# Kernel optimization log

Measured on AMD Instinct MI355X. Metric: run time of the kernel, lower is better.

Reference implementation:

```python
import math
import jax
import jax.numpy as jnp
from jax import lax

D_MODEL = 1024
BATCH = 2
SEQ = 8192
DEPTH = 2

GRID_W = 64
CTX_LEN = 256

F32 = jnp.float32
NORM_EPS = 1e-6

DN_ALPHA = (2.0 * DEPTH) ** 0.25
DN_BETA = (8.0 * DEPTH) ** -0.25

MLA_HEADS = 8
MLA_NOPE = 64
MLA_ROPE = 32
MLA_V = 64
MLA_Q_LORA = 384
MLA_KV_LORA = 256
MLA_SCALE = (MLA_NOPE + MLA_ROPE) ** -0.5
ROPE_BASE = 10000.0
Q_BLOCK = 128

S5_WIDTH = 512
S5_GROUP = 16
S5_GROUPS = S5_WIDTH // S5_GROUP
S5_STATE = 64
S5_DT_MIN = 1e-3
S5_DT_MAX = 1e-1

EVEN_IN = MLA_Q_LORA + MLA_KV_LORA + MLA_ROPE + S5_WIDTH
EVEN_MIX = MLA_HEADS * MLA_V + S5_WIDTH

HG_HEADS = 8
HG_DK = 128
HG_DV = D_MODEL // HG_HEADS
HG_WIDTH = HG_HEADS * HG_DK
HG_VWIDTH = HG_HEADS * HG_DV
HG_IN = 3 * HG_WIDTH + 2 * HG_VWIDTH
HG_CHUNK = 64

FFN_HIDDEN = 2816
CONV_WIDTH = 3

N_EVEN = (DEPTH + 1) // 2
N_ODD = DEPTH // 2


def _layer_norm(x, g, b):
    xf = x.astype(F32)
    mu = jnp.mean(xf, -1, keepdims=True)
    var = jnp.mean(jnp.square(xf - mu), -1, keepdims=True)
    y = (xf - mu) * lax.rsqrt(var + NORM_EPS)
    return (y * g.astype(F32) + b.astype(F32)).astype(x.dtype)


def _rms_norm(x, g):
    xf = x.astype(F32)
    y = xf * lax.rsqrt(jnp.mean(jnp.square(xf), -1, keepdims=True) + NORM_EPS)
    return (y * g.astype(F32)).astype(x.dtype)


def _axial_rope_tables(length):
    rows = length // GRID_W
    row = jnp.repeat(jnp.arange(rows, dtype=F32), GRID_W)
    col = jnp.tile(jnp.arange(GRID_W, dtype=F32), rows)
    n_freq = MLA_ROPE // 4
    inv = ROPE_BASE ** (-jnp.arange(n_freq, dtype=F32) / n_freq)
    ar = row[:, None] * inv
    ac = col[:, None] * inv
    ang = jnp.concatenate([ar, ar, ac, ac], axis=-1)
    return jnp.cos(ang), jnp.sin(ang)


def _rope(x, cos, sin):
    xs = x.reshape(x.shape[:-1] + (2, 2, MLA_ROPE // 4))
    rot = jnp.stack([-xs[..., 1, :], xs[..., 0, :]], axis=-2).reshape(x.shape)
    return (x * cos + rot * sin).astype(x.dtype)


def _mla_qkv(cq, ckv, kr, q_norm, w_uq, kv_norm, w_ukv, rope):
    b, l = cq.shape[:2]
    q = (_rms_norm(cq, q_norm) @ w_uq).reshape(b, l, MLA_HEADS, MLA_NOPE + MLA_ROPE)
    kv = (_rms_norm(ckv, kv_norm) @ w_ukv).reshape(b, l, MLA_HEADS, MLA_NOPE + MLA_V)
    q_nope, q_rope = q[..., :MLA_NOPE], q[..., MLA_NOPE:]
    k_nope, v = kv[..., :MLA_NOPE], kv[..., MLA_NOPE:]
    if rope is not None:
        cos, sin = rope
        q_rope = _rope(q_rope, cos[:, None], sin[:, None])
        kr = _rope(kr, cos, sin)
    q = jnp.concatenate([q_nope, q_rope], -1)
    k = jnp.concatenate([k_nope, jnp.broadcast_to(kr[:, :, None, :], (b, l, MLA_HEADS, MLA_ROPE))], -1)
    return q, k, v


def _softmax_attend(q, k, v):
    s = jnp.einsum('bqhd,bkhd->bhqk', q, k, preferred_element_type=F32) * MLA_SCALE
    p = jax.nn.softmax(s, axis=-1).astype(v.dtype)
    return jnp.einsum('bhqk,bkhd->bqhd', p, v)


def _blocked_attend(q, k, v):
    b, l, h, d = q.shape
    qb = q.reshape(b, l // Q_BLOCK, Q_BLOCK, h, d).transpose(1, 0, 2, 3, 4)
    ob = lax.map(lambda qq: _softmax_attend(qq, k, v), qb)
    return ob.transpose(1, 0, 2, 3, 4).reshape(b, l, h, v.shape[-1])


def _s5_discretize(lam_re, lam_im, log_dt, b_re, b_im):
    lam_re, lam_im = lam_re.astype(F32), lam_im.astype(F32)
    dt = jnp.exp(log_dt.astype(F32))[:, None]
    mag = jnp.exp(lam_re * dt)
    lb_re = mag * jnp.cos(lam_im * dt)
    lb_im = mag * jnp.sin(lam_im * dt)
    den = lam_re * lam_re + lam_im * lam_im
    nr = lb_re - 1.0
    fr = (nr * lam_re + lb_im * lam_im) / den
    fi = (lb_im * lam_re - nr * lam_im) / den
    b_re, b_im = b_re.astype(F32), b_im.astype(F32)
    bb_re = fr[..., None] * b_re - fi[..., None] * b_im
    bb_im = fr[..., None] * b_im + fi[..., None] * b_re
    return lb_re, lb_im, bb_re, bb_im


def _s5_combine(e1, e2):
    a1r, a1i, b1r, b1i = e1
    a2r, a2i, b2r, b2i = e2
    return (a2r * a1r - a2i * a1i,
            a2r * a1i + a2i * a1r,
            a2r * b1r - a2i * b1i + b2r,
            a2r * b1i + a2i * b1r + b2i)


def _s5_states(u, lb_re, lb_im, bb_re, bb_im, h0):
    x_re = jnp.einsum('blgp,gnp->blgn', u, bb_re)
    x_im = jnp.einsum('blgp,gnp->blgn', u, bb_im)
    if h0 is not None:
        h_re, h_im = h0
        x_re = x_re.at[:, 0].add(lb_re * h_re - lb_im * h_im)
        x_im = x_im.at[:, 0].add(lb_re * h_im + lb_im * h_re)
    a_re = jnp.broadcast_to(lb_re, x_re.shape)
    a_im = jnp.broadcast_to(lb_im, x_im.shape)
    _, _, s_re, s_im = lax.associative_scan(_s5_combine, (a_re, a_im, x_re, x_im), axis=1)
    return s_re, s_im


def _s5_bidirectional(u, disc, c_re, c_im, h0s, need_out):
    y = None
    finals = []
    for d in range(2):
        ud = u if d == 0 else jnp.flip(u, 1)
        s_re, s_im = _s5_states(ud, *disc[d], None if h0s is None else h0s[d])
        finals.append((s_re[:, -1], s_im[:, -1]))
        if need_out:
            yd = (jnp.einsum('blgn,gpn->blgp', s_re, c_re[d].astype(F32))
                  - jnp.einsum('blgn,gpn->blgp', s_im, c_im[d].astype(F32)))
            yd = yd if d == 0 else jnp.flip(yd, 1)
            y = yd if y is None else y + yd
    return y, finals


def _even_mixer(u_ctx, u_lat, w_in, q_norm, w_uq, kv_norm, w_ukv, lam_re, lam_im, log_dt,
                b_re, b_im, c_re, c_im, d_skip, w_glu, w_out, need_ctx):
    cuts = [MLA_Q_LORA, MLA_Q_LORA + MLA_KV_LORA, MLA_Q_LORA + MLA_KV_LORA + MLA_ROPE]
    cq_c, ckv_c, kr_c, s_c = jnp.split(u_ctx @ w_in, cuts, axis=-1)
    cq_l, ckv_l, kr_l, s_l = jnp.split(u_lat @ w_in, cuts, axis=-1)
    b, l = u_lat.shape[:2]
    lc = u_ctx.shape[1]
    rope = _axial_rope_tables(l)
    q_c, k_c, v_c = _mla_qkv(cq_c, ckv_c, kr_c, q_norm, w_uq, kv_norm, w_ukv, None)
    q_l, k_l, v_l = _mla_qkv(cq_l, ckv_l, kr_l, q_norm, w_uq, kv_norm, w_ukv, rope)
    k_all = jnp.concatenate([k_c, k_l], axis=1)
    v_all = jnp.concatenate([v_c, v_l], axis=1)
    att_l = _blocked_attend(q_l, k_all, v_all).reshape(b, l, MLA_HEADS * MLA_V)
    disc = [_s5_discretize(lam_re[d], lam_im[d], log_dt[d], b_re[d], b_im[d]) for d in range(2)]
    us_c = s_c.astype(F32).reshape(b, lc, S5_GROUPS, S5_GROUP)
    us_l = s_l.astype(F32).reshape(b, l, S5_GROUPS, S5_GROUP)
    ys_c, fin_c = _s5_bidirectional(us_c, disc, c_re, c_im, None, need_ctx)
    ys_l, _ = _s5_bidirectional(us_l, disc, c_re, c_im, fin_c, True)
    d_g = d_skip.astype(F32).reshape(S5_GROUPS, S5_GROUP)

    def s5_out(y, us):
        z = (y + d_g * us).reshape(us.shape[0], us.shape[1], S5_WIDTH)
        z = jax.nn.gelu(z).astype(u_lat.dtype)
        return z * jax.nn.sigmoid(z @ w_glu)

    y_lat = jnp.concatenate([att_l, s5_out(ys_l, us_l)], -1) @ w_out
    y_ctx = None
    if need_ctx:
        att_c = _softmax_attend(q_c, k_c, v_c).reshape(b, lc, MLA_HEADS * MLA_V)
        y_ctx = jnp.concatenate([att_c, s5_out(ys_c, us_c)], -1) @ w_out
    return y_ctx, y_lat


def _hgrn_chunk_scan(q, k, v, logf, s0):
    b, l, h, _ = q.shape
    nc = l // HG_CHUNK

    def to_chunks(t):
        return t.reshape(b, nc, HG_CHUNK, h, t.shape[-1]).transpose(1, 0, 3, 2, 4)

    tri = jnp.tril(jnp.ones((HG_CHUNK, HG_CHUNK), dtype=bool))[:, :, None]

    def step(state, xs):
        qc, kc, vc, gc = xs
        cum = jnp.cumsum(gc, axis=-2)
        last = cum[..., -1:, :]
        dec = jnp.exp(jnp.where(tri, cum[..., :, None, :] - cum[..., None, :, :], -jnp.inf))
        scores = jnp.einsum('bhtk,bhsk,bhtsk->bhts', qc, kc, dec)
        o = (jnp.einsum('bhts,bhsv->bhtv', scores, vc)
             + jnp.einsum('bhtk,bhkv->bhtv', qc * jnp.exp(cum), state))
        state = (jnp.exp(last)[..., 0, :, None] * state
                 + jnp.einsum('bhsk,bhsv->bhkv', kc * jnp.exp(last - cum), vc))
        return state, o

    s_fin, o = lax.scan(step, s0, (to_chunks(q), to_chunks(k), to_chunks(v), to_chunks(logf)))
    o = o.transpose(1, 0, 3, 2, 4).reshape(b, l, h, v.shape[-1])
    return o, s_fin


def _hgrn_final_state(k, v, logf):
    tail = jnp.flip(jnp.cumsum(jnp.flip(logf, 1), axis=1), 1) - logf
    return jnp.einsum('blhk,blhv->bhkv', k * jnp.exp(tail), v)


def _odd_mixer(u_ctx, u_lat, w_in, lb, norm_g, w_out, need_ctx):
    cuts = [HG_WIDTH, 2 * HG_WIDTH, 3 * HG_WIDTH, 3 * HG_WIDTH + HG_VWIDTH]

    def prep(u):
        bb, ll = u.shape[:2]
        q, ff, fb, i, g = jnp.split(u @ w_in, cuts, axis=-1)
        heads = lambda t: t.astype(F32).reshape(bb, ll, HG_HEADS, -1)
        dirs = []
        for d, fpre in enumerate((ff, fb)):
            lbd = lb[d].reshape(HG_HEADS, HG_DK)
            f = lbd + (1.0 - lbd) * jax.nn.sigmoid(heads(fpre))
            dirs.append((1.0 - f, jnp.log(f)))
        return heads(q), heads(i), g, dirs

    q_c, v_c, g_c, dirs_c = prep(u_ctx)
    q_l, v_l, g_l, dirs_l = prep(u_lat)
    ident = lambda t: t
    flip = lambda t: jnp.flip(t, 1)
    o_c = None
    o_l = None
    for d in range(2):
        fl = ident if d == 0 else flip
        k_c, lf_c = dirs_c[d]
        k_l, lf_l = dirs_l[d]
        if need_ctx:
            s0 = jnp.zeros((u_ctx.shape[0], HG_HEADS, HG_DK, HG_DV), F32)
            oc, s_c = _hgrn_chunk_scan(fl(q_c), fl(k_c), fl(v_c), fl(lf_c), s0)
# ... rest of the reference not shown
```

## Files before the change

kernel.hip:

```cpp
#include <hip/hip_runtime.h>
#include <cstdio>
#include <cstdint>
#include <cmath>
namespace pg8 {
#define PG8_LAS __attribute__((address_space(3)))
typedef unsigned short bf16_t;
typedef short bf16x8 __attribute__((ext_vector_type(8)));
typedef float f32x4 __attribute__((ext_vector_type(4)));
typedef unsigned u32x4 __attribute__((ext_vector_type(4)));
constexpr int BM = 256, BK = 64, HALF = 128, HTB = HALF * BK * 2  , STAGE_BYTES = 8 * HTB, NXCD = 8, WGM = 8;

__host__ __device__ __forceinline__ int lds_byte(int r, int c) { const int st = (r >> 4) * 2 + (c >> 5), rr = r & 15, cc = c & 31, ob = rr * 64 + cc * 2; return st * 1024 + (ob ^ (((ob >> 9) & 1) << 5)); }
__host__ __device__ __forceinline__ void stage_rc(int b, int& R, int& C) { const int st = b / 1024, sb = b % 1024, swz = sb ^ (((sb >> 9) & 1) << 5); R = (st >> 1) * 16 + swz / 64; C = (st & 1) * 32 + (swz % 64) / 2; }
__host__ __device__ __forceinline__ int perm32(int rho) { const int n = rho >> 4, i = rho & 15; return 8 * (i >> 2) + 4 * n + (i & 3); }

struct Unit { int pm, pn; };
struct Gemm { const bf16_t* A; const bf16_t* Bt; int M, N, K, lda, ldb; };

struct StaticOrder {
    int nM, nN, nwg, G, c;
    __host__ __device__ void init(int M, int N, int G_, int c_) { nM = M / BM; nN = N / BM; nwg = nM * nN; G = G_; c = c_; }
    __host__ __device__ bool next(int i, Unit& u) const {
        const long L = (long)i * G + c; if (L >= nwg) return false;
        int wgid = (int)L; { const int q = nwg / NXCD, r = nwg % NXCD, xcd = wgid % NXCD, off = wgid / NXCD; wgid = (xcd < r ? xcd * (q + 1) : r * (q + 1) + (xcd - r) * q) + off; }
// ... 140 lines not shown
    if constexpr (!ALIGN_EPI) { if (wr == 0) PG8_BAR; }
    PG8_BAR;
    if constexpr (Epi::AFTER_DRAIN) { E.fused(acc, cur, wr, wc, fr, fq, lds, wid, lane); S.done(cur); }
#undef PG8_SA
#undef PG8_SB
#undef PG8_STAGE
#undef PG8_LDA
#undef PG8_LDB
#undef PG8_MMA
#undef PG8_WAIT_V
#undef PG8_WAIT_L
#undef PG8_BAR
#undef PG8_SCHED
}
}

constexpr int NWAVES = 8;
constexpr int D = 1024, BATCH = 2, SEQ = 8192, CTXL = 256;
constexpr int TL = BATCH * SEQ;
constexpr int TC = BATCH * CTXL;
constexpr int TT = TL + TC;
constexpr int EVEN_IN = 1184, EVEN_IN_PAD = 1280, CQKV_LD = 672;
constexpr int FFH = 2816, FFG = 1408;
constexpr int TQK = SEQ + CTXL;
constexpr float NORM_EPS = 1e-6f;
constexpr float DN_ALPHA = 1.41421356237f;
constexpr float QSCALE = 0.10206207261596577f * 1.4426950408889634f;

constexpr size_t MiB = 1u << 20;
constexpr size_t WS_CTL = 0, CTL_ZERO_BYTES = 1 * MiB;
constexpr size_t WS_MOD = 1 * MiB;
constexpr size_t WS_LBV = WS_MOD + 160 * 1024;
constexpr size_t WS_ROPE = WS_LBV + 16 * 1024;
constexpr size_t WS_HGINT = 2 * MiB, WS_HGOUTT = 12 * MiB, WS_F1T1 = 14 * MiB, WS_F2T1 = 25 * MiB;
constexpr size_t WS_A = 31 * MiB;
constexpr size_t WS_XC = 64 * MiB;
constexpr size_t WS_WIN0 = 66 * MiB, WS_WUQ = WS_WIN0 + 2560 * 1024, WS_WUKV = WS_WUQ + 768 * 1024, WS_WGLU = WS_WUKV + 512 * 1024,
                 WS_WOUT0 = WS_WGLU + 512 * 1024, WS_F1T0 = 72 * MiB + 512 * 1024, WS_F2T0 = WS_F1T0 + 11 * MiB;
constexpr size_t WS_R = 89 * MiB;
constexpr size_t WS_CQKV = WS_R;
constexpr size_t WS_UG = WS_R + 22 * MiB;
constexpr size_t WS_WF = WS_R + 39 * MiB;
constexpr size_t WS_WC = WS_R + 64 * MiB;
constexpr size_t WS_TOEP = WS_R + 80 * MiB;
constexpr size_t WS_T0 = WS_R + 82 * MiB;
constexpr size_t WS_A64 = WS_T0 + 128 * 1024;
constexpr size_t WS_FIN = WS_R + 83 * MiB;
constexpr size_t WS_SIN = WS_R + 92 * MiB;
constexpr size_t WS_Z = WS_R + 97 * MiB;
constexpr size_t WS_MIX = WS_R + 134 * MiB;
constexpr size_t WS_QB = WS_R + 39 * MiB;
constexpr size_t WS_KB = 31 * MiB;
constexpr size_t WS_VB = WS_R + 114 * MiB;
constexpr size_t WS_H = WS_R;
constexpr size_t WS_HG = WS_R + 91 * MiB;
constexpr size_t WS_QFFI = 66 * MiB;
constexpr size_t WS_G = 198 * MiB;
constexpr size_t WS_O = WS_A;
constexpr size_t WS_SLAB1 = WS_R;
constexpr size_t WS_SLAB2 = WS_R + 140 * MiB;
constexpr size_t WS_END = 256 * MiB;
static_assert(WS_F2T0 + 5632 * 1024 <= WS_R, "layer-0 weights");
static_assert(WS_MIX + (size_t)TT * 1024 * 2 <= WS_END && WS_G + (size_t)TT * 1024 * 2 <= WS_END && WS_HG + (size_t)TT * FFG * 2 <= WS_END, "ws map");
static_assert(WS_WF + 16 * MiB <= WS_WC && WS_QB + (size_t)16 * TQK * 96 * 2 <= WS_WC && WS_WC + 16 * MiB <= WS_TOEP && WS_TOEP + 2 * MiB <= WS_T0 && WS_T0 + MiB <= WS_FIN && WS_FIN + (size_t)32 * 264 * 256 * 4 <= WS_SIN && WS_SIN + (size_t)32 * 264 * 256 * 2 <= WS_Z && WS_Z + (size_t)TT * 512 * 2 <= WS_VB && WS_VB + (size_t)16 * TQK * 64 * 2 <= WS_MIX && WS_KB + (size_t)16 * TQK * 96 * 2 <= WS_XC, "ws map 2");

constexpr int CW_BAR = 4096;
constexpr int RING_OFF = 0, RING_BYTES = 131072;
constexpr int LDSCTL_OFF = RING_BYTES, MISC_OFF = LDSCTL_OFF + 320;
constexpr int LDS_BYTES = 147456;

#define GAS __attribute__((address_space(1)))
#define LAS __attribute__((address_space(3)))
typedef unsigned short bf16;
typedef unsigned v4u __attribute__((ext_vector_type(4)));
typedef unsigned v2u __attribute__((ext_vector_type(2)));
typedef float f32x4 __attribute__((ext_vector_type(4)));
typedef GAS unsigned gu32;
#define RLX_AGENT __ATOMIC_RELAXED, __HIP_MEMORY_SCOPE_AGENT
#define LDS_WAIT() asm volatile("s_waitcnt lgkmcnt(0)" ::: "memory")
__device__ __forceinline__ unsigned f2bf(float f) { unsigned u = __builtin_bit_cast(unsigned, f); return (u + 0x7fffu + ((u >> 16) & 1u)) >> 16; }
__device__ __forceinline__ unsigned pk2(float lo, float hi) { return f2bf(lo) | (f2bf(hi) << 16); }
__device__ __forceinline__ float bflo(unsigned w) { return __builtin_bit_cast(float, w << 16); }
__device__ __forceinline__ float bfhi(unsigned w) { return __builtin_bit_cast(float, w & 0xffff0000u); }
__device__ __forceinline__ float bf2f(bf16 h) { return __builtin_bit_cast(float, (unsigned)h << 16); }
__device__ __forceinline__ void unpack8(v4u w, float* x) { x[0] = bflo(w.x); x[1] = bfhi(w.x); x[2] = bflo(w.y); x[3] = bfhi(w.y); x[4] = bflo(w.z); x[5] = bfhi(w.z); x[6] = bflo(w.w); x[7] = bfhi(w.w); }
__device__ __forceinline__ v4u pack8(const float* x) { v4u w; w.x = pk2(x[0], x[1]); w.y = pk2(x[2], x[3]); w.z = pk2(x[4], x[5]); w.w = pk2(x[6], x[7]); return w; }
__device__ __forceinline__ float sigmoidf_(float x) { return 1.0f / (1.0f + __expf(-x)); }
__device__ __forceinline__ float siluf_(float x) { return x / (1.0f + __expf(-x)); }
__device__ __forceinline__ float gelu_tanh(float x) { const float u = 0.7978845608028654f * (x + 0.044715f * x * x * x); return 0.5f * x * (1.0f + tanhf(u)); }
__device__ __forceinline__ float wave_sum(float v) {
#pragma unroll
    for (int o = 1; o < 64; o <<= 1) v += __shfl_xor(v, o);
    return v;
}

#define XB_TMO      128
#define XB_XCNT(j)  (256  + 64 * (j))
#define XB_XSUB(j)  (1280 + 64 * (j))
#define XB_XGEN(j)  (2304 + 64 * (j))
#define XB_TOP      3328
#define XB_TOPGEN   3392
#define XCD_BAR_WORDS 3456
#define XB_SPIN_CAP (1u << 18)

__device__ __forceinline__ unsigned xb_ld(unsigned* p)              { return __hip_atomic_load(p, __ATOMIC_RELAXED, __HIP_MEMORY_SCOPE_AGENT); }
__device__ __forceinline__ unsigned xb_add(unsigned* p, unsigned v) { return __hip_atomic_fetch_add(p, v, __ATOMIC_RELAXED, __HIP_MEMORY_SCOPE_AGENT); }
// ... 45 lines not shown
            __builtin_amdgcn_fence(__ATOMIC_ACQUIRE, "agent");
            xb_add(&bar[XB_XGEN(b.x)], 1u);
            asm volatile("s_waitcnt vmcnt(0)" ::: "memory");
        } else {
            XB_SPIN(xb_ld(&bar[XB_XGEN(b.x)]) == gen, bar);
            __builtin_amdgcn_fence(__ATOMIC_ACQUIRE, "agent");
            asm volatile("s_waitcnt vmcnt(0)" ::: "memory");
        }
    }
    __syncthreads();
}


struct Frame {
    LAS unsigned char* lds;
    int tid, lane, wave, vcu, G;
};
constexpr int PTR_OFF = LDSCTL_OFF + 1024;
__device__ __forceinline__ const float* inp(const Frame& F, int i) {
    const LAS unsigned* p = (const LAS unsigned*)(F.lds + PTR_OFF) + 2 * i;
    const unsigned lo = __builtin_amdgcn_readfirstlane(p[0]), hi = __builtin_amdgcn_readfirstlane(p[1]);
    return (const float*)(((unsigned long long)hi << 32) | lo);
}
__device__ __forceinline__ unsigned char* ws_(const Frame& F) { return (unsigned char*)inp(F, 31); }
__device__ __forceinline__ float* out_(const Frame& F) { return (float*)inp(F, 32); }
__device__ __forceinline__ int modrow_of(int m) { return m < TL ? (m >> 13) : 2; }
__device__ __forceinline__ const float* xin_row(const Frame& F, int m) { return m < TL ? inp(F, 0) + (size_t)m * D : inp(F, 2) + (size_t)(m - TL) * D; }
__device__ __forceinline__ float* xres_row(const Frame& F, int m) { return m < TL ? out_(F) + (size_t)m * D : (float*)(ws_(F) + WS_XC) + (size_t)(m - TL) * D; }
__device__ __forceinline__ const float* modvec(const Frame& F, int layer, int mr, int part) { return (const float*)(ws_(F) + WS_MOD) + (size_t)(layer * 3 + mr) * 6144 + part * 1024; }

__device__ __forceinline__ void tr_item(const float* W, int ldw, int k0, int n0, bf16* dst, int dpitch, LAS float* scr, int lane) {
    { f32x4 v[8];
#pragma unroll
      for (int i = 0; i < 8; ++i) v[i] = *(const GAS f32x4*)(W + (size_t)(k0 + 8 * i + (lane >> 3)) * ldw + n0 + 4 * (lane & 7));
#pragma unroll
      for (int i = 0; i < 8; ++i) { LAS float* d = scr + (8 * i + (lane >> 3)) * 33 + 4 * (lane & 7); d[0] = v[i].x; d[1] = v[i].y; d[2] = v[i].z; d[3] = v[i].w; } }
    LDS_WAIT(); asm volatile("" ::: "memory");
    const int c = lane & 7;
#pragma unroll
    for (int j = 0; j < 4; ++j) { const int n = (lane >> 3) + 8 * j; const LAS float* s = scr + (8 * c) * 33 + n;
        v4u o; o.x = pk2(s[0 * 33], s[1 * 33]); o.y = pk2(s[2 * 33], s[3 * 33]); o.z = pk2(s[4 * 33], s[5 * 33]); o.w = pk2(s[6 * 33], s[7 * 33]);
        *(GAS v4u*)(dst + (size_t)n * dpitch + 8 * c) = o; }
    LDS_WAIT(); asm volatile("" ::: "memory");
}
__device__ __forceinline__ bool tr_plain(int& r, const float* W, int K, int N, bf16* WT, LAS float* scr, int lane) {
    const int nblk = N / 32, cnt = (K / 64) * nblk;
    if (r >= cnt) { r -= cnt; return false; }
    const int kb = r / nblk, nb = r % nblk;
    tr_item(W, N, 64 * kb, 32 * nb, WT + (size_t)(32 * nb) * K + 64 * kb, K, scr, lane); return true;
}
__device__ __forceinline__ bool tr_ffn1(int& r, const float* W, bf16* WT, LAS float* scr, int lane) {
    const int nblk = 5632 / 32, cnt = 16 * nblk;
    if (r >= cnt) { r -= cnt; return false; }
    const int kb = r / nblk, nb = r % nblk, n0 = 32 * nb, half = n0 / FFH, j = n0 % FFH, g = j / FFG, jj = j % FFG, drow = g * FFH + half * FFG + jj;
    tr_item(W, 5632, 64 * kb, n0, WT + (size_t)drow * 1024 + 64 * kb, 1024, scr, lane); return true;
}
__device__ __forceinline__ void p0_prologue(Frame& F) {
    {
        LAS float* sv = (LAS float*)(F.lds + RING_OFF);
        LAS float* red = sv + 3072;
        for (int i = F.tid; i < 3072; i += 512) { const int r = i >> 10, k = i & 1023; const float cv = (r < 2) ? inp(F, 1)[r * 1024 + k] : inp(F, 3)[k]; sv[i] = cv / (1.0f + __expf(-cv)); }
        __syncthreads();
        for (int it = blockIdx.x; it < 192; it += F.G) {
            const int layer = it / 96, cg = it % 96, col = cg * 64 + F.lane, k0 = F.wave * 128;
            const float* w = inp(F, 4) + ((size_t)layer * 1024 + k0) * 6144 + col;
            float a0 = 0.f, a1 = 0.f, a2 = 0.f;
#pragma unroll 16
            for (int k = 0; k < 128; ++k) { const float wv = w[(size_t)k * 6144]; a0 += sv[k0 + k] * wv; a1 += sv[1024 + k0 + k] * wv; a2 += sv[2048 + k0 + k] * wv; }
            red[(F.wave * 3 + 0) * 64 + F.lane] = a0; red[(F.wave * 3 + 1) * 64 + F.lane] = a1; red[(F.wave * 3 + 2) * 64 + F.lane] = a2;
            __syncthreads();
            if (F.tid < 192) { const int r = F.tid >> 6, l = F.tid & 63; float s = inp(F, 5)[layer * 6144 + cg * 64 + l];
#pragma unroll
                for (int wv = 0; wv < 8; ++wv) s += red[(wv * 3 + r) * 64 + l];
                ((float*)(ws_(F) + WS_MOD))[(size_t)(layer * 3 + r) * 6144 + cg * 64 + l] = s; }
            __syncthreads();
        }
        __syncthreads();
    }
    {
        const int gt = F.vcu * 512 + F.tid, NT = F.G * 512;
        for (int i = gt; i < 2048; i += NT) { const int dir = i >> 10, c = i & 1023; const float l0 = inp(F, 28)[(0 * 2 + dir) * 1024 + c], l1 = inp(F, 28)[(1 * 2 + dir) * 1024 + c];
            ((float*)(ws_(F) + WS_LBV))[i] = 1.0f / (1.0f + expf(l0 - l1)); }
        for (int i = gt; i < 1024; i += NT) { const int pos = i >> 3, f = i & 7; const float inv = powf(10000.0f, -(float)f / 8.0f); const float ang = (float)pos * inv;
            ((float*)(ws_(F) + WS_ROPE))[2 * i] = cosf(ang); ((float*)(ws_(F) + WS_ROPE))[2 * i + 1] = sinf(ang); }
        for (int i = gt; i < 96 * 1024 / 8; i += NT) ((GAS v4u*)(ws_(F) + WS_WIN0 + (size_t)1184 * 1024 * 2))[i] = (v4u){0u, 0u, 0u, 0u};
    }
    {
        LAS float* scr = (LAS float*)(F.lds + RING_OFF + F.wave * 16384);
        const int gw = F.vcu * NWAVES + F.wave, NGW = F.G * NWAVES;
        constexpr int NITEMS = 592 + 144 + 128 + 128 + 512 + 2 * 2816 + 2 * 1408 + 2560 + 512;
        for (int it = gw; it < NITEMS; it += NGW) {
            int r = it;
            if (tr_plain(r, inp(F, 12), 1024, 1184, (bf16*)(ws_(F) + WS_WIN0), scr, F.lane)) continue;
            if (tr_plain(r, inp(F, 14), 384, 768, (bf16*)(ws_(F) + WS_WUQ), scr, F.lane)) continue;
            if (tr_plain(r, inp(F, 16), 256, 1024, (bf16*)(ws_(F) + WS_WUKV), scr, F.lane)) continue;
            if (tr_plain(r, inp(F, 25), 512, 512, (bf16*)(ws_(F) + WS_WGLU), scr, F.lane)) continue;
            if (tr_plain(r, inp(F, 26), 1024, 1024, (bf16*)(ws_(F) + WS_WOUT0), scr, F.lane)) continue;
            if (tr_ffn1(r, inp(F, 8), (bf16*)(ws_(F) + WS_F1T0), scr, F.lane)) continue;
            if (tr_ffn1(r, inp(F, 8) + (size_t)1024 * 5632, (bf16*)(ws_(F) + WS_F1T1), scr, F.lane)) continue;
            if (tr_plain(r, inp(F, 11), 2816, 1024, (bf16*)(ws_(F) + WS_F2T0), scr, F.lane)) continue;
            if (tr_plain(r, inp(F, 11) + (size_t)2816 * 1024, 2816, 1024, (bf16*)(ws_(F) + WS_F2T1), scr, F.lane)) continue;
            if (tr_plain(r, inp(F, 27), 1024, 5120, (bf16*)(ws_(F) + WS_HGINT), scr, F.lane)) continue;
            tr_plain(r, inp(F, 30), 1024, 1024, (bf16*)(ws_(F) + WS_HGOUTT), scr, F.lane);
        }
    }
}

// ... 35 lines not shown
        }
#pragma unroll
        for (int j = 0; j < 4; ++j) { s0 += (v[j].x + v[j].y) + (v[j].z + v[j].w); s1 += (w[j].x + w[j].y) + (w[j].z + w[j].w); }
        const float mean0 = wave_sum(s0) * (1.f / D), mean1 = wave_sum(s1) * (1.f / D); float q0 = 0.f, q1 = 0.f;
#pragma unroll
        for (int j = 0; j < 4; ++j) { v[j] = v[j] - mean0; w[j] = w[j] - mean1; q0 += (v[j].x * v[j].x + v[j].y * v[j].y) + (v[j].z * v[j].z + v[j].w * v[j].w); q1 += (w[j].x * w[j].x + w[j].y * w[j].y) + (w[j].z * w[j].z + w[j].w * w[j].w); }
        const float r0 = 1.f / sqrtf(wave_sum(q0) * (1.f / D) + NORM_EPS), r1 = 1.f / sqrtf(wave_sum(q1) * (1.f / D) + NORM_EPS);
#pragma unroll
        for (int j = 0; j < 4; ++j) { const f32x4 g4 = gg[64 * j], b4 = bb[64 * j]; v[j] = v[j] * r0 * g4 + b4; w[j] = w[j] * r1 * g4 + b4; xr0[64 * j] = (m0 >= TL) ? v[j] * DN_ALPHA : v[j]; if (has1) xr1[64 * j] = (m1 >= TL) ? w[j] * DN_ALPHA : w[j]; }
        if (next_layer >= 0) { store_mod_bf16(F, v, m0, next_layer, next_part_sh); if (has1) store_mod_bf16(F, w, m1, next_layer, next_part_sh); }
    }
}
__device__ __forceinline__ void ph_mla_norm(Frame& F) {
    const int gw = F.vcu * NWAVES + F.wave, NGW = F.G * NWAVES;
    bf16* CQ = (bf16*)(ws_(F) + WS_CQKV); bf16* Kb = (bf16*)(ws_(F) + WS_KB); const float* rope = (const float*)(ws_(F) + WS_ROPE);
    for (int m = gw; m < TT; m += NGW) {
        bf16* row = CQ + (size_t)m * CQKV_LD;
        {
            float x[8]; float ss = 0.f; const bool act = F.lane < 48;
            if (act) { unpack8(*(const GAS v4u*)(row + 8 * F.lane), x);
#pragma unroll
                for (int j = 0; j < 8; ++j) ss += x[j] * x[j]; }
            const float sc = 1.f / sqrtf(wave_sum(ss) * (1.f / 384.f) + NORM_EPS);
            if (act) {
#pragma unroll
                for (int j = 0; j < 8; ++j) x[j] = x[j] * sc * inp(F, 13)[8 * F.lane + j];
                *(GAS v4u*)(row + 8 * F.lane) = pack8(x); }
        }
        {
            float x[8]; float ss = 0.f; const bool act = F.lane < 32;
            if (act) { unpack8(*(const GAS v4u*)(row + 384 + 8 * F.lane), x);
#pragma unroll
                for (int j = 0; j < 8; ++j) ss += x[j] * x[j]; }
            const float sc = 1.f / sqrtf(wave_sum(ss) * (1.f / 256.f) + NORM_EPS);
            if (act) {
#pragma unroll
                for (int j = 0; j < 8; ++j) x[j] = x[j] * sc * inp(F, 15)[8 * F.lane + j];
                *(GAS v4u*)(row + 384 + 8 * F.lane) = pack8(x); }
        }
        {
            const bool isctx = m >= TL; const int b = isctx ? ((m - TL) >> 8) : (m >> 13), t = isctx ? ((m - TL) & 255) : (m & 8191), tk = isctx ? t : CTXL + t;
            const int h = F.lane >> 3, i0 = (F.lane & 7) * 4;
            const v2u w = *(const GAS v2u*)(row + 640 + i0);
            float x[4] = {bflo(w.x), bfhi(w.x), bflo(w.y), bfhi(w.y)}, o[4];
#pragma unroll
            for (int j = 0; j < 4; ++j) { const float p = __shfl_xor(x[j], 2); const int idx = i0 + j, a = idx >> 4, half = (idx >> 3) & 1, f = idx & 7, pos = a ? (t & 63) : (t >> 6);
                const float cs = rope[2 * (pos * 8 + f)], sn = rope[2 * (pos * 8 + f) + 1];
                o[j] = isctx ? x[j] : (half ? x[j] * cs + p * sn : x[j] * cs - p * sn); }
            v2u ow; ow.x = pk2(o[0], o[1]); ow.y = pk2(o[2], o[3]);
            *(GAS v2u*)(Kb + ((size_t)(b * 8 + h) * TQK + tk) * 96 + 64 + i0) = ow;
        }
    }
}
__device__ __forceinline__ void ph_convgate(Frame& F, int nrows, int layer, int grp) {
    const int gw = F.vcu * NWAVES + F.wave, NGW = F.G * NWAVES;
    const bf16* H = (const bf16*)(ws_(F) + WS_H); bf16* HG = (bf16*)(ws_(F) + WS_HG);
    const float* cw = inp(F, 9) + (size_t)layer * 3 * FFH + grp * FFG; const float* cb = inp(F, 10) + (size_t)layer * FFH + grp * FFG;
    for (int m = gw; m < nrows; m += NGW) {
        const bool isctx = m >= TL; const int t = isctx ? ((m - TL) & 255) : (m & 8191), len = isctx ? CTXL : SEQ;
        const bool hp = t > 0, hn = t < len - 1;
#pragma unroll
        for (int ci = 0; ci < 3; ++ci) { const int ch = F.lane + 64 * ci; if (ch >= FFG / 8) break;
            const int j0 = 8 * ch; float ac[8], ap[8], an[8], gt[8], o[8];
            unpack8(*(const GAS v4u*)(H + (size_t)m * FFH + j0), ac); unpack8(*(const GAS v4u*)(H + (size_t)m * FFH + FFG + j0), gt);
            if (hp) unpack8(*(const GAS v4u*)(H + (size_t)(m - 1) * FFH + j0), ap); else {
#pragma unroll
                for (int j = 0; j < 8; ++j) ap[j] = 0.f; }
            if (hn) unpack8(*(const GAS v4u*)(H + (size_t)(m + 1) * FFH + j0), an); else {
#pragma unroll
                for (int j = 0; j < 8; ++j) an[j] = 0.f; }
#pragma unroll
            for (int j = 0; j < 8; ++j) { const float cv = cb[j0 + j] + cw[j0 + j] * ap[j] + cw[FFH + j0 + j] * ac[j] + cw[2 * FFH + j0 + j] * an[j]; o[j] = siluf_(cv) * gt[j]; }
            *(GAS v4u*)(HG + (size_t)m * FFG + j0) = pack8(o);
        }
    }
}
__device__ __forceinline__ void ph_hg_gate(Frame& F) {
    const int gw = F.vcu * NWAVES + F.wave, NGW = F.G * NWAVES;
    bf16* O = (bf16*)(ws_(F) + WS_O); const bf16* G = (const bf16*)(ws_(F) + WS_G);
    const int c0 = 16 * F.lane; float ng[16];
#pragma unroll
    for (int j = 0; j < 16; ++j) ng[j] = inp(F, 29)[(c0 + j) & 127];
    for (int m = gw; m < TL; m += NGW) {
        float o[16], g[16]; unpack8(*(const GAS v4u*)(O + (size_t)m * D + c0), o); unpack8(*(const GAS v4u*)(O + (size_t)m * D + c0 + 8), o + 8);
        unpack8(*(const GAS v4u*)(G + (size_t)m * D + c0), g); unpack8(*(const GAS v4u*)(G + (size_t)m * D + c0 + 8), g + 8);
        float ss = 0.f;
#pragma unroll
        for (int j = 0; j < 16; ++j) ss += o[j] * o[j];
        ss += __shfl_xor(ss, 1); ss += __shfl_xor(ss, 2); ss += __shfl_xor(ss, 4);
        const float sc = 1.f / sqrtf(ss * (1.f / 128.f) + NORM_EPS);
#pragma unroll
        for (int j = 0; j < 16; ++j) o[j] = o[j] * sc * ng[j] * siluf_(g[j]);
        *(GAS v4u*)(O + (size_t)m * D + c0) = pack8(o); *(GAS v4u*)(O + (size_t)m * D + c0 + 8) = pack8(o + 8);
    }
}

typedef short bf16x8_t __attribute__((ext_vector_type(8)));
typedef float f32x16 __attribute__((ext_vector_type(16)));
__device__ __forceinline__ int crow(int r, int hi) { return (r & 3) + 8 * (r >> 2) + 4 * hi; }
constexpr int NCH = TT / 64;
__device__ __forceinline__ void p0_s5_tables(Frame& F) {
    LAS unsigned char* L = F.lds + RING_OFF;
    LAS double* lam = (LAS double*)L;
    LAS float* bb = (LAS float*)(L + 1024);
    LAS float* cc = (LAS float*)(L + 1024 + 8192);
    LAS float* pw = (LAS float*)(L + 1024 + 16384);
    unsigned char* ws = ws_(F);
    for (int item = (int)blockIdx.x - 192; item >= 0 && item < 64; item += F.G) {
        const int g = item >> 1, d = item & 1;
        __syncthreads();
        if (F.tid < 64) { const int n = F.tid, pi = (d * 32 + g) * 64 + n;
            const double lre = inp(F, 17)[pi], lim = inp(F, 18)[pi], dt = exp((double)inp(F, 19)[d * 32 + g]);
            const double mag = exp(lre * dt), are = mag * cos(lim * dt), aim = mag * sin(lim * dt), den = lre * lre + lim * lim, nr = are - 1.0;
            const double fr = (nr * lre + aim * lim) / den, fi = (aim * lre - nr * lim) / den;
            lam[2 * n] = lre * dt; lam[2 * n + 1] = lim * dt;
            for (int q = 0; q < 16; ++q) { const double br = inp(F, 20)[(size_t)pi * 16 + q], bi = inp(F, 21)[(size_t)pi * 16 + q];
                bb[(n * 16 + q) * 2] = (float)(fr * br - fi * bi); bb[(n * 16 + q) * 2 + 1] = (float)(fr * bi + fi * br); } }
        for (int i = F.tid; i < 1024; i += 512) { const int p = i >> 6, n = i & 63; cc[i * 2] = inp(F, 22)[((size_t)(d * 32 + g) * 16 + p) * 64 + n]; cc[i * 2 + 1] = inp(F, 23)[((size_t)(d * 32 + g) * 16 + p) * 64 + n]; }
        __syncthreads();
        if (F.tid < 64) { const int n = F.tid; const double m1 = exp(lam[2 * n]), ar = m1 * cos(lam[2 * n + 1]), ai = m1 * sin(lam[2 * n + 1]);
            double pr = 1.0, pim = 0.0;
// ... 418 lines not shown
    __device__ __forceinline__ void operator()(int row, int col, f32x4 v0, f32x4 v1) const {
        float zz[8]; unpack8(*(const GAS v4u*)(z + (size_t)row * 512 + col), zz);
        float o[8];
#pragma unroll
        for (int j = 0; j < 4; ++j) { o[j] = zz[j] * sigmoidf_(v0[j]); o[4 + j] = zz[4 + j] * sigmoidf_(v1[j]); }
        *(GAS v4u*)(mix + (size_t)row * D + 512 + col) = pack8(o);
    }
};
struct FQ {
    bf16* qb; const float* rope;
    __device__ __forceinline__ void operator()(int row, int col, f32x4 v0, f32x4 v1) const {
        float x[8] = {v0[0], v0[1], v0[2], v0[3], v1[0], v1[1], v1[2], v1[3]}, p[8];
#pragma unroll
        for (int j = 0; j < 8; ++j) p[j] = __shfl_xor(x[j], 16);
        const bool isctx = row >= TL; const int b = isctx ? ((row - TL) >> 8) : (row >> 13), t = isctx ? ((row - TL) & 255) : (row & 8191), tq = isctx ? SEQ + t : t;
        const int h = col / 96, d = col - h * 96;
        if (d >= 64 && !isctx) { const int idx = d - 64, a = idx >> 4, half = (idx >> 3) & 1, pos = a ? (t & 63) : (t >> 6);
#pragma unroll
            for (int f = 0; f < 8; ++f) { const float cs = rope[2 * (pos * 8 + f)], sn = rope[2 * (pos * 8 + f) + 1]; x[f] = half ? x[f] * cs + p[f] * sn : x[f] * cs - p[f] * sn; } }
#pragma unroll
        for (int j = 0; j < 8; ++j) x[j] *= QSCALE;
        *(GAS v4u*)(qb + ((size_t)(b * 8 + h) * TQK + tq) * 96 + d) = pack8(x);
        asm volatile("" ::: "memory");
    }
};
struct FKV {
    bf16* kb; bf16* vb;
    __device__ __forceinline__ void operator()(int row, int col, f32x4 v0, f32x4 v1) const {
        v4u w; w.x = pg8::cvt_pk_bf16(v0[0], v0[1]); w.y = pg8::cvt_pk_bf16(v0[2], v0[3]); w.z = pg8::cvt_pk_bf16(v1[0], v1[1]); w.w = pg8::cvt_pk_bf16(v1[2], v1[3]);
        const bool isctx = row >= TL; const int b = isctx ? ((row - TL) >> 8) : (row >> 13), t = isctx ? ((row - TL) & 255) : (row & 8191), tk = isctx ? t : CTXL + t;
        const int h = col >> 7, e = col & 127;
        if (e < 64) *(GAS v4u*)(kb + ((size_t)(b * 8 + h) * TQK + tk) * 96 + e) = w;
        else { const int kk = tk & 63, pos = (kk & 48) | (kk & 3) | ((kk & 4) << 1) | ((kk & 8) >> 1);
            bf16* p = vb + (((size_t)(b * 8 + h) * (TQK / 64) + (tk >> 6)) * 64 + (e - 64)) * 64 + pos;
            p[0] = (bf16)(w.x & 0xffffu); p[64] = (bf16)(w.x >> 16); p[128] = (bf16)(w.y & 0xffffu); p[192] = (bf16)(w.y >> 16);
            p[256] = (bf16)(w.z & 0xffffu); p[320] = (bf16)(w.z >> 16); p[384] = (bf16)(w.w & 0xffffu); p[448] = (bf16)(w.w >> 16); }
    }
};
struct FResid {
    float* xl; float* xc; const float* gate;
    int first; int row_off;
    __device__ __forceinline__ void operator()(int row_, int col, f32x4 v) const {
        const int row = row_ + row_off;
        const f32x4 gv = *(const GAS f32x4*)(gate + (size_t)modrow_of(row) * 6144 + col);
        if (row < TL) { float* xp = xl + (size_t)row * D + col; const f32x4 xo = *(const GAS f32x4*)xp; *(GAS f32x4*)xp = (first ? xo * DN_ALPHA : xo) + gv * v; }
        else { float* xp = xc + (size_t)(row - TL) * D + col; *(GAS f32x4*)xp = *(const GAS f32x4*)xp + gv * v; }
    }
};
struct FHgIn {
    bf16* qffi; bf16* g;
    __device__ __forceinline__ void operator()(int row, int col, f32x4 v0, f32x4 v1) const {
        v4u w; w.x = pg8::cvt_pk_bf16(v0[0], v0[1]); w.y = pg8::cvt_pk_bf16(v0[2], v0[3]); w.z = pg8::cvt_pk_bf16(v1[0], v1[1]); w.w = pg8::cvt_pk_bf16(v1[2], v1[3]);
        if (col < 4096) *(GAS v4u*)(qffi + (size_t)row * 4096 + col) = w; else *(GAS v4u*)(g + (size_t)row * D + (col - 4096)) = w;
    }
};
template <class E> __device__ __forceinline__ void run_gemm_off(Frame& F, const bf16* A, int lda, const bf16* Bt, int ldb, int M, int N, int K, const E& e, int boff) {
    pg8::Gemm g{A, Bt, M, N, K, lda, ldb}; pg8::StaticOrder S; S.init(M, N, F.G, (int)((blockIdx.x + F.G - boff) % F.G));
    pg8::gemm_phase<E, pg8::StaticOrder, true, true>(F.lds + RING_OFF, g, S, e);
}
template <class E> __device__ __forceinline__ void run_gemm(Frame& F, const bf16* A, int lda, const bf16* Bt, int ldb, int M, int N, int K, const E& e) {
    pg8::Gemm g{A, Bt, M, N, K, lda, ldb}; pg8::StaticOrder S; S.init(M, N, F.G, (int)blockIdx.x);
    pg8::gemm_phase<E, pg8::StaticOrder, true, true>(F.lds + RING_OFF, g, S, e);
}

constexpr int NPH = 32;
struct Args { const float* in[31]; float* out; unsigned char* ws; int ph_lo, ph_hi; };
__global__ void __launch_bounds__(NWAVES * 64, 2) mk_fwd(Args args) {
    extern __shared__ __attribute__((aligned(16))) unsigned char lds[];
    Frame F;
    F.lds = (LAS unsigned char*)lds;
    F.tid = threadIdx.x; F.lane = F.tid & 63; F.wave = __builtin_amdgcn_readfirstlane(F.tid >> 6);
    F.G = gridDim.x; { const int bx = blockIdx.x; F.vcu = (F.G % 8 == 0) ? (bx % 8) * (F.G / 8) + bx / 8 : bx; }
    for (int u = F.tid; u < (LDS_BYTES - LDSCTL_OFF) / 4; u += NWAVES * 64) ((LAS unsigned*)(F.lds + LDSCTL_OFF))[u] = 0u;
    __syncthreads();
    if (F.tid == 0) {
#pragma unroll
        for (int i = 0; i < 31; ++i) ((LAS unsigned long long*)(F.lds + PTR_OFF))[i] = (unsigned long long)args.in[i];
        ((LAS unsigned long long*)(F.lds + PTR_OFF))[31] = (unsigned long long)args.ws; ((LAS unsigned long long*)(F.lds + PTR_OFF))[32] = (unsigned long long)args.out;
    }
    __syncthreads();
    const int lo = args.ph_lo, hi = args.ph_hi;
    const bool multi = (hi - lo) > 1;
    if (multi) (void)xcd_barrier_post((unsigned*)ws_(F) + CW_BAR, (volatile LAS unsigned*)(F.lds + MISC_OFF) + 8);
#ifndef ONLY_PHASE
#define ONLY_PHASE -1
#endif
#define WSP ws_(F)
#define MODP ((const float*)(ws_(F) + WS_MOD))
#define ABUF ((bf16*)(ws_(F) + WS_A))
#ifndef SKIP_PHASE
#define SKIP_PHASE -1
#endif
#define IN(k) ((ONLY_PHASE < 0 || ONLY_PHASE == (k)) && SKIP_PHASE != (k) && lo <= (k) && (k) < hi)
#define SEAM(k) do { if (IN(k) && IN((k) + 1)) { XcdBarrier bar_; bar_.bar = (unsigned*)ws_(F) + CW_BAR; bar_.x = xb_xcc_id(); bar_.st = (volatile LAS unsigned*)(F.lds + MISC_OFF) + 8; xcd_barrier(bar_); } asm volatile("" : "+v"(F.tid), "+v"(F.lane)); } while (0)
    int pk = 0;
#ifndef REPEAT_PHASE
#define REPEAT_PHASE -1
#endif
#define PHASE(...) do { if (IN(pk)) { __VA_ARGS__ } if (REPEAT_PHASE == pk && IN(pk)) { { XcdBarrier bar_; bar_.bar = (unsigned*)ws_(F) + CW_BAR; bar_.x = xb_xcc_id(); bar_.st = (volatile LAS unsigned*)(F.lds + MISC_OFF) + 8; xcd_barrier(bar_); } asm volatile("" : "+v"(F.tid), "+v"(F.lane)); { __VA_ARGS__ } } SEAM(pk); ++pk; } while (0)
    PHASE( p0_prologue(F); p0_s5_tables(F); );
    PHASE( ph_init_rows(F); );
    PHASE( pg8::Epi8<FInProj> e{{(bf16*)(WSP + WS_CQKV), (bf16*)(WSP + WS_UG)}}; run_gemm(F, ABUF, D, (const bf16*)(WSP + WS_WIN0), D, TT, EVEN_IN_PAD, D, e); );
    PHASE( ph_s5_finals(F); );
    PHASE( ph_s5_carry(F); );
    PHASE( ph_mla_norm(F); );
    PHASE(
        { pg8::Epi8<FQ> e{{(bf16*)(WSP + WS_QB), (const float*)(WSP + WS_ROPE)}}; run_gemm(F, (const bf16*)(WSP + WS_CQKV), CQKV_LD, (const bf16*)(WSP + WS_WUQ), 384, TT, 768, 384, e); }
        { pg8::Epi8<FKV> e{{(bf16*)(WSP + WS_KB), (bf16*)(WSP + WS_VB)}}; run_gemm(F, (const bf16*)(WSP + WS_CQKV) + 384, CQKV_LD, (const bf16*)(WSP + WS_WUKV), 256, TT, 1024, 256, e); }
    );
    PHASE( ph_s5_out(F); );
    PHASE( ph_attn(F); );
    PHASE( pg8::Epi8<FGlu> e{{(const bf16*)(WSP + WS_Z), (bf16*)(WSP + WS_MIX)}}; run_gemm(F, (const bf16*)(WSP + WS_Z), 512, (const bf16*)(WSP + WS_WGLU), 512, TT, 512, 512, e); );
    PHASE( pg8::Epi4<FResid> e{{out_(F), (float*)(WSP + WS_XC), MODP + 0 * 3 * 6144 + 2 * 1024, 1, 0}}; run_gemm(F, (const bf16*)(WSP + WS_MIX), D, (const bf16*)(WSP + WS_WOUT0), D, TT, D, D, e); );
    PHASE( ph_layernorm(F, TT, 0, 0, 0, 3, nullptr, 0); );
#pragma unroll
    for (int grp = 0; grp < 2; ++grp) {
        PHASE( pg8::Epi8<FBf16> e{{(bf16*)(WSP + WS_H), FFH}}; run_gemm(F, ABUF, D, (const bf16*)(WSP + WS_F1T0) + (size_t)grp * FFH * D, D, TT, FFH, D, e); );
        PHASE( ph_convgate(F, TT, 0, grp); );
        PHASE( pg8::Epi4<FResid> e{{out_(F), (float*)(WSP + WS_XC), MODP + 0 * 3 * 6144 + 5 * 1024, grp == 0 ? 1 : 0, 0}}; run_gemm(F, (const bf16*)(WSP + WS_HG), FFG, (const bf16*)(WSP + WS_F2T0) + grp * FFG, FFH, TT, D, FFG, e); );
    }
    PHASE( ph_layernorm(F, TT, 0, 1, 1, 0, nullptr, 0); );
    PHASE( pg8::Epi8<FHgIn> e{{(bf16*)(WSP + WS_QFFI), (bf16*)(WSP + WS_G)}}; run_gemm(F, ABUF, D, (const bf16*)(WSP + WS_HGINT), D, TT, 5120, D, e); );
    PHASE( ph_hgrn_states(F); );
    PHASE( ph_hgrn_out(F); );
    PHASE( ph_hg_gate(F); );
    PHASE( pg8::Epi4<FResid> e{{out_(F), (float*)(WSP + WS_XC), MODP + 1 * 3 * 6144 + 2 * 1024, 1, 0}}; run_gemm(F, (const bf16*)(WSP + WS_O), D, (const bf16*)(WSP + WS_HGOUTT), D, TL, D, D, e); );
    PHASE( ph_layernorm(F, TL, 1, 0, 1, 3); );
#pragma unroll
    for (int grp = 0; grp < 2; ++grp) {
        PHASE( pg8::Epi8<FBf16> e{{(bf16*)(WSP + WS_H), FFH}}; run_gemm(F, ABUF, D, (const bf16*)(WSP + WS_F1T1) + (size_t)grp * FFH * D, D, TL, FFH, D, e); );
        PHASE( ph_convgate(F, TL, 1, grp); );
        PHASE( pg8::Epi4<FResid> e{{out_(F), (float*)(WSP + WS_XC), MODP + 1 * 3 * 6144 + 5 * 1024, grp == 0 ? 1 : 0, 0}}; run_gemm(F, (const bf16*)(WSP + WS_HG), FFG, (const bf16*)(WSP + WS_F2T1) + grp * FFG, FFH, TL, D, FFG, e); );
    }
    PHASE( ph_layernorm(F, TL, 1, 1, -1, 0); );
#undef PHASE
#undef IN
#undef SEAM
}

extern "C" void kernel_launch(void* const* d_in, const int* in_sizes, int n_in, void* d_out, int out_size, void* d_ws, size_t ws_size, hipStream_t stream) {
    static int grid = 0;
    if (grid == 0) {
        if (n_in != 31 || out_size != TL * D || ws_size < WS_END) { fprintf(stderr, "kernel_launch: unexpected shapes n_in %d out %d ws %zu\n", n_in, out_size, ws_size); grid = -1; return; }
        int dev = 0, cus = 0;
        if (hipGetDevice(&dev) != hipSuccess || hipDeviceGetAttribute(&cus, hipDeviceAttributeMultiprocessorCount, dev) != hipSuccess) { grid = -1; return; }
        if (hipFuncSetAttribute((const void*)mk_fwd, hipFuncAttributeMaxDynamicSharedMemorySize, LDS_BYTES) != hipSuccess) { fprintf(stderr, "kernel_launch: hipFuncSetAttribute failed\n"); grid = -1; return; }
        int per_cu = 0;
        if (hipOccupancyMaxActiveBlocksPerMultiprocessor(&per_cu, (const void*)mk_fwd, NWAVES * 64, LDS_BYTES) != hipSuccess || per_cu < 1) fprintf(stderr, "kernel_launch: occupancy query says %d\n", per_cu);
        (void)hipGetLastError();
        grid = cus;
    }
    if (grid < 0) return;
    if (hipMemsetAsync((char*)d_ws + WS_CTL, 0, CTL_ZERO_BYTES, stream) != hipSuccess) return;
    Args a{};
    for (int i = 0; i < 31; ++i) a.in[i] = (const float*)d_in[i];
    a.out = (float*)d_out; a.ws = (unsigned char*)d_ws;
#ifndef MK_ONE_LAUNCH
#define MK_ONE_LAUNCH 1
#endif
    if (MK_ONE_LAUNCH) { a.ph_lo = 0; a.ph_hi = NPH; hipLaunchKernelGGL(mk_fwd, dim3(grid), dim3(NWAVES * 64), LDS_BYTES, stream, a); }
    else for (int p = 0; p < NPH; ++p) { a.ph_lo = p; a.ph_hi = p + 1; hipLaunchKernelGGL(mk_fwd, dim3(grid), dim3(NWAVES * 64), LDS_BYTES, stream, a); }
}
```

Baseline: 2.569 ms.

## Fuse depthwise conv and gate into FFN up-projection GEMM epilogue

Reorders the FFN first-layer weight rows so each GEMM tile holds matching activation and gate columns, then computes the width-3 depthwise conv, SiLU and gating directly in the GEMM epilogue using cross-lane shuffles within 64-row groups. Only the rows at 64-row group edges are finished afterwards by a small fix-up phase, which reads boundary activations and gates saved to a side buffer. This removes the full bf16 hidden write and re-read plus most of the separate conv-gate pass. The cost is a heavier epilogue with extra shuffles, register pressure and another grid phase for the edge rows.

```diff
diff --git a/kernel.hip b/kernel.hip
--- a/kernel.hip
+++ b/kernel.hip
@@ -216,6 +216,8 @@
 constexpr size_t WS_QB = WS_R + 39 * MiB;
 constexpr size_t WS_KB = 31 * MiB;
 constexpr size_t WS_VB = WS_R + 114 * MiB;
+constexpr size_t WS_AB = WS_R;
+constexpr size_t WS_GB = WS_R + 4 * MiB;
 constexpr size_t WS_H = WS_R;
 constexpr size_t WS_HG = WS_R + 91 * MiB;
 constexpr size_t WS_QFFI = 66 * MiB;
@@ -367,7 +369,7 @@
 __device__ __forceinline__ bool tr_ffn1(int& r, const float* W, bf16* WT, LAS float* scr, int lane) {
     const int nblk = 5632 / 32, cnt = 16 * nblk;
     if (r >= cnt) { r -= cnt; return false; }
-    const int kb = r / nblk, nb = r % nblk, n0 = 32 * nb, half = n0 / FFH, j = n0 % FFH, g = j / FFG, jj = j % FFG, drow = g * FFH + half * FFG + jj;
+    const int kb = r / nblk, nb = r % nblk, n0 = 32 * nb, half = n0 / FFH, j = n0 % FFH, g = j / FFG, jj = j % FFG, drow = g * FFH + (jj >> 7) * 256 + half * 128 + (jj & 127);
     tr_item(W, 5632, 64 * kb, n0, WT + (size_t)drow * 1024 + 64 * kb, 1024, scr, lane); return true;
 }
 __device__ __forceinline__ void p0_prologue(Frame& F) {
@@ -509,21 +511,27 @@
         }
     }
 }
-__device__ __forceinline__ void ph_convgate(Frame& F, int nrows, int layer, int grp) {
+__device__ __forceinline__ void ph_convfix(Frame& F, int nrows, int layer, int grp) {
     const int gw = F.vcu * NWAVES + F.wave, NGW = F.G * NWAVES;
-    const bf16* H = (const bf16*)(ws_(F) + WS_H); bf16* HG = (bf16*)(ws_(F) + WS_HG);
+    const bf16* AB = (const bf16*)(ws_(F) + WS_AB); const bf16* GB = (const bf16*)(ws_(F) + WS_GB); bf16* HG = (bf16*)(ws_(F) + WS_HG);
     const float* cw = inp(F, 9) + (size_t)layer * 3 * FFH + grp * FFG; const float* cb = inp(F, 10) + (size_t)layer * FFH + grp * FFG;
-    for (int m = gw; m < nrows; m += NGW) {
+    const int nedge = (nrows / 64) * 2;
+    for (int er = gw; er < nedge; er += NGW) {
+        const int g64 = er >> 1, which = er & 1, m = 64 * g64 + (which ? 63 : 0);
         const bool isctx = m >= TL; const int t = isctx ? ((m - TL) & 255) : (m & 8191), len = isctx ? CTXL : SEQ;
         const bool hp = t > 0, hn = t < len - 1;
+        const bf16* ac_ = AB + (size_t)(g64 * 4 + (which ? 3 : 0)) * FFG;
+        const bf16* ap_ = which ? AB + (size_t)(g64 * 4 + 2) * FFG : AB + (size_t)((g64 - 1) * 4 + 3) * FFG;
+        const bf16* an_ = which ? AB + (size_t)((g64 + 1) * 4 + 0) * FFG : AB + (size_t)(g64 * 4 + 1) * FFG;
+        const bf16* gt_ = GB + (size_t)(g64 * 2 + which) * FFG;
 #pragma unroll
         for (int ci = 0; ci < 3; ++ci) { const int ch = F.lane + 64 * ci; if (ch >= FFG / 8) break;
             const int j0 = 8 * ch; float ac[8], ap[8], an[8], gt[8], o[8];
-            unpack8(*(const GAS v4u*)(H + (size_t)m * FFH + j0), ac); unpack8(*(const GAS v4u*)(H + (size_t)m * FFH + FFG + j0), gt);
-            if (hp) unpack8(*(const GAS v4u*)(H + (size_t)(m - 1) * FFH + j0), ap); else {
+            unpack8(*(const GAS v4u*)(ac_ + j0), ac); unpack8(*(const GAS v4u*)(gt_ + j0), gt);
+            if (hp) unpack8(*(const GAS v4u*)(ap_ + j0), ap); else {
 #pragma unroll
                 for (int j = 0; j < 8; ++j) ap[j] = 0.f; }
-            if (hn) unpack8(*(const GAS v4u*)(H + (size_t)(m + 1) * FFH + j0), an); else {
+            if (hn) unpack8(*(const GAS v4u*)(an_ + j0), an); else {
 #pragma unroll
                 for (int j = 0; j < 8; ++j) an[j] = 0.f; }
 #pragma unroll
@@ -1048,6 +1056,38 @@
     __device__ __forceinline__ void operator()(int row, int col, f32x4 v0, f32x4 v1) const {
         v4u w; w.x = pg8::cvt_pk_bf16(v0[0], v0[1]); w.y = pg8::cvt_pk_bf16(v0[2], v0[3]); w.z = pg8::cvt_pk_bf16(v1[0], v1[1]); w.w = pg8::cvt_pk_bf16(v1[2], v1[3]);
         if (col < 4096) *(GAS v4u*)(qffi + (size_t)row * 4096 + col) = w; else *(GAS v4u*)(g + (size_t)row * D + (col - 4096)) = w;
+    }
+};
+struct EpiConvGate {
+    static constexpr bool PERM = true, AFTER_DRAIN = false;
+    bf16* hg; bf16* ab; bf16* gb; const float* cw; const float* cb;
+    __device__ __forceinline__ void operator()(const pg8::f32x4 (&acc)[2][2][4][2], const pg8::Unit& u, int wr, int wc, int fr, int fq) const {
+        const int hc0 = 128 * u.pn + 32 * wc + 8 * fq;
+#pragma unroll
+        for (int ai = 0; ai < 2; ++ai) {
+            const int rowbase = u.pm * 256 + 128 * ai + 64 * wr, g64 = rowbase >> 6;
+#pragma unroll
+            for (int n = 0; n < 2; ++n) {
+                const int hc = hc0 + 4 * n;
+                const f32x4 w0 = *(const GAS f32x4*)(cw + hc), w1 = *(const GAS f32x4*)(cw + FFH + hc), w2 = *(const GAS f32x4*)(cw + 2 * FFH + hc), b0 = *(const GAS f32x4*)(cb + hc);
+                float out[4][4];
+#pragma unroll
+                for (int e = 0; e < 4; ++e) { float a[4], up[4], dn[4], l15[4], l0[4];
+#pragma unroll
+                    for (int m = 0; m < 4; ++m) { a[m] = acc[ai][0][m][n][e]; up[m] = __shfl_up(a[m], 1, 16); dn[m] = __shfl_down(a[m], 1, 16); l15[m] = __shfl(a[m], 15, 16); l0[m] = __shfl(a[m], 0, 16); }
+#pragma unroll
+                    for (int m = 0; m < 4; ++m) { const float prev = fr > 0 ? up[m] : (m > 0 ? l15[m > 0 ? m - 1 : 0] : 0.f), next = fr < 15 ? dn[m] : (m < 3 ? l0[m < 3 ? m + 1 : 3] : 0.f);
+                        const float cv = b0[e] + w0[e] * prev + w1[e] * a[m] + w2[e] * next; out[m][e] = siluf_(cv) * acc[ai][1][m][n][e]; } }
+#pragma unroll
+                for (int m = 0; m < 4; ++m) { const int r64 = 16 * m + fr, row = rowbase + r64;
+                    if (r64 != 0 && r64 != 63) { v2u w; w.x = pk2(out[m][0], out[m][1]); w.y = pk2(out[m][2], out[m][3]); *(GAS v2u*)(hg + (size_t)row * FFG + hc) = w; }
+                    if (r64 <= 1 || r64 >= 62) { const int slot = r64 <= 1 ? r64 : r64 - 60; const f32x4 ra = acc[ai][0][m][n];
+                        v2u w; w.x = pk2(ra[0], ra[1]); w.y = pk2(ra[2], ra[3]); *(GAS v2u*)(ab + (size_t)(g64 * 4 + slot) * FFG + hc) = w;
+                        if (r64 == 0 || r64 == 63) { const f32x4 rg = acc[ai][1][m][n]; v2u wg; wg.x = pk2(rg[0], rg[1]); wg.y = pk2(rg[2], rg[3]); *(GAS v2u*)(gb + (size_t)(g64 * 2 + (r64 == 63 ? 1 : 0)) * FFG + hc) = wg; } }
+                }
+                __builtin_amdgcn_sched_barrier(0);
+            }
+        }
     }
 };
 template <class E> __device__ __forceinline__ void run_gemm_off(Frame& F, const bf16* A, int lda, const bf16* Bt, int ldb, int M, int N, int K, const E& e, int boff) {
@@ -1111,8 +1151,8 @@
     PHASE( ph_layernorm(F, TT, 0, 0, 0, 3, nullptr, 0); );
 #pragma unroll
     for (int grp = 0; grp < 2; ++grp) {
-        PHASE( pg8::Epi8<FBf16> e{{(bf16*)(WSP + WS_H), FFH}}; run_gemm(F, ABUF, D, (const bf16*)(WSP + WS_F1T0) + (size_t)grp * FFH * D, D, TT, FFH, D, e); );
-        PHASE( ph_convgate(F, TT, 0, grp); );
+        PHASE( EpiConvGate e{(bf16*)(WSP + WS_HG), (bf16*)(WSP + WS_AB), (bf16*)(WSP + WS_GB), inp(F, 9) + (size_t)0 * 3 * FFH + grp * FFG, inp(F, 10) + (size_t)0 * FFH + grp * FFG}; run_gemm(F, ABUF, D, (const bf16*)(WSP + WS_F1T0) + (size_t)grp * FFH * D, D, TT, FFH, D, e); );
+        PHASE( ph_convfix(F, TT, 0, grp); );
         PHASE( pg8::Epi4<FResid> e{{out_(F), (float*)(WSP + WS_XC), MODP + 0 * 3 * 6144 + 5 * 1024, grp == 0 ? 1 : 0, 0}}; run_gemm(F, (const bf16*)(WSP + WS_HG), FFG, (const bf16*)(WSP + WS_F2T0) + grp * FFG, FFH, TT, D, FFG, e); );
     }
     PHASE( ph_layernorm(F, TT, 0, 1, 1, 0, nullptr, 0); );
@@ -1124,8 +1164,8 @@
     PHASE( ph_layernorm(F, TL, 1, 0, 1, 3); );
 #pragma unroll
     for (int grp = 0; grp < 2; ++grp) {
-        PHASE( pg8::Epi8<FBf16> e{{(bf16*)(WSP + WS_H), FFH}}; run_gemm(F, ABUF, D, (const bf16*)(WSP + WS_F1T1) + (size_t)grp * FFH * D, D, TL, FFH, D, e); );
-        PHASE( ph_convgate(F, TL, 1, grp); );
+        PHASE( EpiConvGate e{(bf16*)(WSP + WS_HG), (bf16*)(WSP + WS_AB), (bf16*)(WSP + WS_GB), inp(F, 9) + (size_t)1 * 3 * FFH + grp * FFG, inp(F, 10) + (size_t)1 * FFH + grp * FFG}; run_gemm(F, ABUF, D, (const bf16*)(WSP + WS_F1T1) + (size_t)grp * FFH * D, D, TL, FFH, D, e); );
+        PHASE( ph_convfix(F, TL, 1, grp); );
         PHASE( pg8::Epi4<FResid> e{{out_(F), (float*)(WSP + WS_XC), MODP + 1 * 3 * 6144 + 5 * 1024, grp == 0 ? 1 : 0, 0}}; run_gemm(F, (const bf16*)(WSP + WS_HG), FFG, (const bf16*)(WSP + WS_F2T1) + grp * FFG, FFH, TL, D, FFG, e); );
     }
     PHASE( ph_layernorm(F, TL, 1, 1, -1, 0); );
```

Result: faster. 2.463 ms (-4.1%).
